# Kernel optimization log

Measured on AMD Instinct MI355X. Metric: run time of the kernel, lower is better.

The kernel has to match this reference:

```python
"""Hybrid parallel-branch diffusion backbone trunk (DEPTH layers) over latent tokens with an un-noised context prefix.

Inputs:
  x      (BATCH, SEQ, D_MODEL)     noisy latent tokens (raster order over a grid of width GRID_W)
  c      (BATCH, D_MODEL)          per-sample conditioning vector (timestep + pooled condition)
  ctx    (BATCH, CTX_LEN, D_MODEL) context tokens (prefix of the same trunk)
  c_ctx  (D_MODEL,)                learned constant conditioning for context tokens
  per-layer weights stacked on a leading DEPTH axis.
Output:
  (BATCH, SEQ, D_MODEL) latent stream after DEPTH layers.

Each layer: sandwich-normed adaLN-modulated token-mixing sub-layer made of four parallel
branches (bidirectional multi-scale retention, 2-D Fourier mixing, chunked spatial-gating MLP,
short gated convolution) fed by one combined input projection, merged by per-channel sigmoid
gates and one output projection; then a sandwich-normed adaLN-modulated SwiGLU FFN.
"""
import jax, jax.numpy as jnp
from jax import lax

D_MODEL = 2048
BATCH = 8
SEQ = 4096
DEPTH = 4

CTX_LEN = 256
GRID_W = 64
MIX_W = 512
N_BRANCH = 4
GROUP_DIM = 128
N_GROUPS = MIX_W // GROUP_DIM
RET_CHUNK = 128
SGU_CHUNK = 128
CONV_W = 3
D_FF = -(-8 * D_MODEL // (3 * 256)) * 256
ROPE_BASE = 10000.0
RET_DECAY_EXP0 = 5
EPS = 1e-6

Q_OFF = 0
K_OFF = MIX_W
V_OFF = 2 * MIX_W
G_OFF = 3 * MIX_W
F_OFF = 4 * MIX_W
U_OFF = 5 * MIX_W
SC_OFF = 7 * MIX_W
GATE_OFF = 10 * MIX_W
IN_W = GATE_OFF + N_BRANCH * D_MODEL


def rmsnorm(x, g):
    xf = x.astype(jnp.float32)
    y = xf * lax.rsqrt(jnp.mean(xf * xf, axis=-1, keepdims=True) + EPS)
    return (y * g.astype(jnp.float32)).astype(x.dtype)


def group_rms(z):
    zf = z.astype(jnp.float32)
    return zf * lax.rsqrt(jnp.mean(zf * zf, axis=-1, keepdims=True) + EPS)


def modulate(h, shift, scale):
    return h * (1 + scale) + shift


def adaln(cond, w, b):
    m = jax.nn.silu(cond) @ w + b
    return jnp.split(m, 6, axis=-1)


def _rotate(x, pos):
    n = x.shape[-1]
    freqs = ROPE_BASE ** (-jnp.arange(0, n, 2, dtype=jnp.float32) / n)
    ang = pos.astype(jnp.float32)[:, None] * freqs[None, :]
    cos = jnp.cos(ang)[:, None, :].astype(x.dtype)
    sin = jnp.sin(ang)[:, None, :].astype(x.dtype)
    x1, x2 = x[..., : n // 2], x[..., n // 2:]
    return jnp.concatenate([x1 * cos - x2 * sin, x1 * sin + x2 * cos], axis=-1)


def rope_2d(x):
    L = x.shape[1]
    t = jnp.arange(L)
    h = x.shape[-1] // 2
    return jnp.concatenate([_rotate(x[..., :h], t // GRID_W), _rotate(x[..., h:], t % GRID_W)], axis=-1)


def retention_scan(q, k, v, log_g, s0):
    """Chunkwise-recurrent retention in the forward order. q,k,v (B,L,H,d) f32; log_g (H,); s0 (B,H,d,d)."""
    Bsz, L, H, d = q.shape
    C = RET_CHUNK
    n = L // C
    lg = log_g.astype(jnp.float32)
    qc = q.reshape(Bsz, n, C, H, d)
    kc = k.reshape(Bsz, n, C, H, d)
    vc = v.reshape(Bsz, n, C, H, d)
    i = jnp.arange(C, dtype=jnp.float32)
    rel = i[:, None] - i[None, :]
    decay = jnp.where(rel >= 0, jnp.exp(lg[:, None, None] * jnp.maximum(rel, 0.0)[None]), 0.0)
    scores = jnp.einsum('bnihd,bnjhd->bnhij', qc, kc) * decay[None, None]
    inner = jnp.einsum('bnhij,bnjhd->bnihd', scores, vc)
    k_w = jnp.exp(lg[None, :] * (C - 1 - i)[:, None])
    ds = jnp.einsum('bnjhd,bnjhe->nbhde', kc * k_w[None, None, :, :, None], vc)
    chunk_decay = jnp.exp(lg * C)[None, :, None, None]

    def step(s, ds_n):
        return chunk_decay * s + ds_n, s

    _, s_prev = lax.scan(step, s0.astype(jnp.float32), ds)
    q_w = jnp.exp(lg[None, :] * (i + 1)[:, None])
    cross = jnp.einsum('bnihd,nbhde->bnihe', qc * q_w[None, None, :, :, None], s_prev)
    return (inner + cross).reshape(Bsz, L, H, d)


def retention_state(k, v, log_g):
    """Final forward-order retention state after a whole sequence: sum_m gamma^(L-1-m) k_m v_m^T."""
    L = k.shape[1]
    lg = log_g.astype(jnp.float32)
    w = jnp.exp(lg[None, :] * (L - 1 - jnp.arange(L, dtype=jnp.float32))[:, None])
    return jnp.einsum('blhd,blhe->bhde', k * w[None, :, :, None], v)


def bidir_retention(q, k, v, log_g2, s0_f, s0_b):
    fwd = retention_scan(q, k, v, log_g2[0], s0_f)
    bwd = retention_scan(jnp.flip(q, 1), jnp.flip(k, 1), jnp.flip(v, 1), log_g2[1], s0_b)
    return fwd + jnp.flip(bwd, 1)


def ctx_states(kv, log_g2):
    Bsz, L, _ = kv.shape
    k = kv[..., :MIX_W].astype(jnp.float32).reshape(Bsz, L, N_GROUPS, GROUP_DIM) * GROUP_DIM ** -0.5
    v = kv[..., MIX_W:].astype(jnp.float32).reshape(Bsz, L, N_GROUPS, GROUP_DIM)
    s_f = retention_state(k, v, log_g2[0])
    s_b = retention_state(jnp.flip(k, 1), jnp.flip(v, 1), log_g2[1])
    return s_f, s_b


def fourier_mix(z):
    Bsz, L, _ = z.shape
    zg = z.astype(jnp.float32).reshape(Bsz, L, N_GROUPS, GROUP_DIM)
    y = jnp.fft.fftn(zg, axes=(1, 3), norm="ortho").real
    return y.reshape(Bsz, L, MIX_W).astype(z.dtype)


def spatial_gating(z, w_s, b_s):
    Bsz, L, _ = z.shape
    z = jax.nn.gelu(z)
    u, v = z[..., :MIX_W], z[..., MIX_W:]
    vg = v.astype(jnp.float32).reshape(Bsz, L // SGU_CHUNK, SGU_CHUNK, N_GROUPS, GROUP_DIM)
    mu = jnp.mean(vg, axis=-1, keepdims=True)
    var = jnp.mean(jnp.square(vg - mu), axis=-1, keepdims=True)
    vg = (vg - mu) * lax.rsqrt(var + EPS)
    s = jnp.einsum('bnpgc,gqp->bnqgc', vg, w_s.astype(jnp.float32)) \
        + jnp.transpose(b_s.astype(jnp.float32))[None, None, :, :, None]
    return (u.astype(jnp.float32) * s.reshape(Bsz, L, MIX_W)).astype(z.dtype)


def conv3(y, w):
    C = y.shape[-1]
    return lax.conv_general_dilated(y, w[:, None, :].astype(y.dtype), window_strides=(1,),
                                    padding=((CONV_W // 2, CONV_W // 2),),
                                    dimension_numbers=('NWC', 'WIO', 'NWC'), feature_group_count=C)


def short_conv_mix(z, w, is_latent):
    Bsz, L, _ = z.shape
    b, cg, xv = z[..., :MIX_W], z[..., MIX_W:2 * MIX_W], z[..., 2 * MIX_W:]
    y = cg * xv
    if is_latent:
        rows = L // GRID_W
        y = conv3(y.reshape(Bsz * rows, GRID_W, MIX_W), w).reshape(Bsz, L, MIX_W)
    else:
        y = conv3(y, w)
    return b * y


def token_mix(proj, log_g2, conv_w, sgu_w, sgu_b, w_branch, w_out, s0_f, s0_b, is_latent):
    Bsz, L, _ = proj.shape
    heads = lambda z: z.astype(jnp.float32).reshape(Bsz, L, N_GROUPS, GROUP_DIM)
    q = heads(proj[..., Q_OFF:Q_OFF + MIX_W])
    k = heads(proj[..., K_OFF:K_OFF + MIX_W]) * GROUP_DIM ** -0.5
    v = heads(proj[..., V_OFF:V_OFF + MIX_W])
    g = proj[..., G_OFF:G_OFF + MIX_W]
    if is_latent:
        q, k = rope_2d(q), rope_2d(k)
    ret = bidir_retention(q, k, v, log_g2, s0_f, s0_b)
    y_a = jax.nn.silu(g) * group_rms(ret).reshape(Bsz, L, MIX_W).astype(g.dtype)
    y_b = fourier_mix(proj[..., F_OFF:F_OFF + MIX_W])
    y_c = spatial_gating(proj[..., U_OFF:U_OFF + 2 * MIX_W], sgu_w, sgu_b)
    y_d = short_conv_mix(proj[..., SC_OFF:SC_OFF + 3 * MIX_W], conv_w, is_latent)
    branches = jnp.stack([y_a, y_b, y_c, y_d], axis=2).astype(proj.dtype)
    gates = jax.nn.sigmoid(proj[..., GATE_OFF:].reshape(Bsz, L, N_BRANCH, D_MODEL))
    merged = jnp.sum(gates * jnp.einsum('blnm,nmd->blnd', branches, w_branch), axis=2)
    return merged @ w_out


def swiglu(h, w1, w2):
    a = h @ w1
    return (jax.nn.silu(a[..., :D_FF]) * a[..., D_FF:]) @ w2


def setup_inputs(seed: int = 0) -> dict:
    key = jax.random.key(seed)
    ks = jax.random.split(key, 16)
    f32 = jnp.float32
    nrm = lambda k, s: jax.random.normal(k, s, f32)
    base_lg = jnp.log1p(-jnp.exp2(-(RET_DECAY_EXP0 + jnp.arange(N_GROUPS, dtype=f32))))
    return {
        "x": nrm(ks[0], (BATCH, SEQ, D_MODEL)),
        "c": nrm(ks[1], (BATCH, D_MODEL)),
        "ctx": nrm(ks[2], (BATCH, CTX_LEN, D_MODEL)),
        "c_ctx": nrm(ks[3], (D_MODEL,)),
        "ada_w": nrm(ks[4], (DEPTH, D_MODEL, 6 * D_MODEL)) * (0.5 * D_MODEL ** -0.5),
        "ada_b": nrm(ks[5], (DEPTH, 6 * D_MODEL)) * 0.01,
        "norm_g": 1.0 + 0.02 * nrm(ks[6], (DEPTH, 4, D_MODEL)),
        "w_in": nrm(ks[7], (DEPTH, D_MODEL, IN_W)) * D_MODEL ** -0.5,
        "ret_log_decay": base_lg[None, None, :] * (1.0 + 0.05 * nrm(ks[8], (DEPTH, 2, N_GROUPS))),
        "conv_w": nrm(ks[9], (DEPTH, CONV_W, MIX_W)) * CONV_W ** -0.5,
        "sgu_w": nrm(ks[10], (DEPTH, N_GROUPS, SGU_CHUNK, SGU_CHUNK)) * SGU_CHUNK ** -0.5,
        "sgu_b": 0.02 * nrm(ks[11], (DEPTH, N_GROUPS, SGU_CHUNK)),
        "w_branch": nrm(ks[12], (DEPTH, N_BRANCH, MIX_W, D_MODEL)) * MIX_W ** -0.5,
        "w_out": nrm(ks[13], (DEPTH, D_MODEL, D_MODEL)) * D_MODEL ** -0.5,
        "ffn_w_in": nrm(ks[14], (DEPTH, D_MODEL, 2 * D_FF)) * D_MODEL ** -0.5,
        "ffn_w_out": nrm(ks[15], (DEPTH, D_FF, D_MODEL)) * D_FF ** -0.5,
    }


def reference(x, c, ctx, c_ctx, ada_w, ada_b, norm_g, w_in, ret_log_decay, conv_w, sgu_w, sgu_b,
              w_branch, w_out, ffn_w_in, ffn_w_out):
    for l in range(DEPTH):
        last = l == DEPTH - 1
        sx1, cx1, gx1, sx2, cx2, gx2 = [m[:, None, :] for m in adaln(c, ada_w[l], ada_b[l])]
        sc1, cc1, gc1, sc2, cc2, gc2 = adaln(c_ctx, ada_w[l], ada_b[l])

        hc = modulate(rmsnorm(ctx, norm_g[l, 0]), sc1, cc1)
        if last:
            kv_c = hc @ w_in[l][:, K_OFF:V_OFF + MIX_W]
        else:
            proj_c = hc @ w_in[l]
            kv_c = proj_c[..., K_OFF:V_OFF + MIX_W]
        s_f, s_b = ctx_states(kv_c, ret_log_decay[l])

        hx = modulate(rmsnorm(x, norm_g[l, 0]), sx1, cx1)
        mix_x = token_mix(hx @ w_in[l], ret_log_decay[l], conv_w[l], sgu_w[l], sgu_b[l],
                          w_branch[l], w_out[l], s_f, s_b, True)
        x = x + gx1 * rmsnorm(mix_x, norm_g[l, 1])
        hx = modulate(rmsnorm(x, norm_g[l, 2]), sx2, cx2)
        x = x + gx2 * rmsnorm(swiglu(hx, ffn_w_in[l], ffn_w_out[l]), norm_g[l, 3])

        if not last:
            zero_s = jnp.zeros_like(s_f)
            mix_c = token_mix(proj_c, ret_log_decay[l], conv_w[l], sgu_w[l], sgu_b[l],
                              w_branch[l], w_out[l], zero_s, zero_s, False)
            ctx = ctx + gc1 * rmsnorm(mix_c, norm_g[l, 1])
            hc = modulate(rmsnorm(ctx, norm_g[l, 2]), sc2, cc2)
            ctx = ctx + gc2 * rmsnorm(swiglu(hc, ffn_w_in[l], ffn_w_out[l]), norm_g[l, 3])
    return x
```

## Files before the change

kernel.hip:

```cpp
#include <hip/hip_runtime.h>
#include <cstdio>
#include <cstdint>

#ifndef PROBE_REP
#define PROBE_REP 0
#endif
#ifndef MK_PER_PHASE_LAUNCH
#define MK_PER_PHASE_LAUNCH 0
#endif

namespace pg8 {
#define PG8_LAS __attribute__((address_space(3)))
typedef unsigned short bf16_t;
typedef short bf16x8 __attribute__((ext_vector_type(8)));
typedef float f32x4 __attribute__((ext_vector_type(4)));
typedef unsigned u32x4 __attribute__((ext_vector_type(4)));
typedef int i32x4 __attribute__((ext_vector_type(4)));
constexpr int BM = 256, BK = 64, HALF = 128, HTB = HALF * BK * 2, STAGE_BYTES = 8 * HTB, NXCD = 8, WGM = 8;

__host__ __device__ __forceinline__ int lds_byte(int r, int c) { const int st = (r >> 4) * 2 + (c >> 5), rr = r & 15, cc = c & 31, ob = rr * 64 + cc * 2; return st * 1024 + (ob ^ (((ob >> 9) & 1) << 5)); }
__host__ __device__ __forceinline__ void stage_rc(int b, int& R, int& C) { const int st = b / 1024, sb = b % 1024, swz = sb ^ (((sb >> 9) & 1) << 5); R = (st >> 1) * 16 + swz / 64; C = (st & 1) * 32 + (swz % 64) / 2; }
__host__ __device__ __forceinline__ int perm32(int rho) { const int n = rho >> 4, i = rho & 15; return 8 * (i >> 2) + 4 * n + (i & 3); }

struct Unit { int row0, col0, z, nt; const char* a; const char* b; };
// ... 445 lines not shown
            u32x4 gw[4][2];
#pragma unroll
            for (int m = 0; m < 4; ++m)
#pragma unroll
                for (int bj = 0; bj < 2; ++bj) gw[m][bj] = *(const u32x4*)(gbase + ((ai * 4 + m) * 2 + bj) * 512);
#pragma unroll
            for (int m = 0; m < 4; ++m)
#pragma unroll
                for (int bj = 0; bj < 2; ++bj) { const u32x4 g = gw[m][bj];
                    const f32x4 s0 = (f32x4){bflo(g.x), bfhi(g.x), bflo(g.y), bfhi(g.y)}, s1 = (f32x4){bflo(g.z), bfhi(g.z), bflo(g.w), bfhi(g.w)};
                    *(u32x4*)((char*)M + ablk(rowb + ai * 128 + m * 16, colb + bj * 128, DM)) = pack8(acc[ai][bj][m][0] * s0, acc[ai][bj][m][1] * s1); }
        }
        return false;
    }
};

template <int NN> struct TileSched {
    int nlat, ntot, cpn0, G, c, nt, ksplit, colbase, kstepB, kstepA; const char* A; const char* B; size_t at, bt;
    __device__ __forceinline__ void init(int cpn0_, int cnN, int G_, int c_, const void* A_, size_t at_, const void* B_, size_t bt_, int nt_, int ksplit_ = 1, int colbase_ = 0, int kstepB_ = 128, int kstepA_ = 128) {
        kstepA = kstepA_; kstepB = kstepB_; colbase = colbase_; nlat = 128 * NN; ntot = nlat + 8 * cnN * ksplit_; cpn0 = cpn0_; G = G_; c = c_; A = (const char*)A_; B = (const char*)B_; at = at_; bt = bt_; nt = nt_; ksplit = ksplit_; }
    __device__ __forceinline__ bool next(int i, Unit& u) const {
        const int L = i * G + c; if (L >= ntot) return false; int pm, pn; size_t koff = 0, koffB = 0; u.z = 0; u.nt = nt;
        if (L < nlat) pg8::map_tile<128, NN>(L, pm, pn);
        else if (ksplit == 1) { const int r = L - nlat; pm = 128 + (r & 7); pn = cpn0 + (r >> 3); }
        else { const int r = L - nlat, ks = r & 3, tl = r >> 2; pm = 128 + (tl & 7); pn = cpn0 + (tl >> 3); u.nt = nt >> 2; u.z = 1 + ks; koff = (size_t)ks * (nt >> 2) * kstepA; koffB = (size_t)ks * (nt >> 2) * kstepB; }
        u.row0 = pm * 256; u.col0 = colbase + pn * 256; u.a = A + (size_t)pm * at + koff; u.b = B + (size_t)pn * bt + koffB; return true; }
};
struct YSched {
    int nM, ntiles, G, c; const char* A; const char* B;
    __device__ __forceinline__ bool next(int i, Unit& u) const {
        const int j = i >> 2, n = i & 3, T = j * G + c; if (T >= ntiles) return false; int pm, pn;
        if (G == 256) { const int x = c & 7, lc = c >> 3; pn = lc & 7; pm = (j < 4) ? 32 * j + 4 * x + (lc >> 3) : 128 + x; }
        else { pn = T & 7; pm = T >> 3; }
        u.row0 = pm * 256; u.col0 = pn * 256; u.z = n; u.nt = MIXW / 64; u.a = A + ((size_t)n * RT * MIXW + (size_t)pm * 256 * MIXW) * 2; u.b = B + ((size_t)(n * DM + pn * 256) * MIXW) * 2; return true; }
};
struct DftSchedL {
    int G, c; const char* A; const char* B;
    __device__ __forceinline__ bool next(int i, Unit& u) const {
        const int L = i * G + c; if (L >= 256) return false;
        const int x = L & 7, li = L >> 3, pm = 4 * (x & 3) + (li & 3), bn = li >> 2, b = 4 * (x >> 2) + (bn >> 1), pn = bn & 1;
        u.row0 = b * SEQ + pm * 256; u.col0 = pn * 256; u.z = 0; u.nt = 4096 / 64; u.a = A + (size_t)pm * 256 * 4096 * 2; u.b = B + ((size_t)(b * 512 + pn * 256) * 4096) * 2; return true; }
};
struct DftSchedC {
    int G, c; const char* A; const char* B;
    __device__ __forceinline__ bool next(int i, Unit& u) const {
        const int L = i * G + c; if (L >= 16) return false; const int b = L >> 1, pn = L & 1;
        u.row0 = RL + b * CTXL; u.col0 = pn * 256; u.z = 0; u.nt = 512 / 64; u.a = A; u.b = B + ((size_t)(b * 512 + pn * 256) * 512) * 2; return true; }
};

struct Frame {
    LAS unsigned char* lds; int tid, lane, wave, G, c;
    unsigned char* ws; const float* in[16]; float* out;
};
__device__ __forceinline__ float wave_sum(float v) {
#pragma unroll
    for (int o = 1; o < 64; o <<= 1) v += __shfl_xor(v, o);
    return v;
}
__device__ __forceinline__ int chunk_row(int b, int ci) { return ci < 2 ? RL + b * CTXL + ci * 128 : b * SEQ + (ci - 2) * 128; }
__device__ __forceinline__ void decode_item(int it, bool lat_only, int& b, int& h, int& ci) {
    if (lat_only) { b = it >> 7; const int r = it & 127; h = r >> 5; ci = 2 + (r & 31); }
    else { b = it / 136; const int r = it % 136; h = r / NCH; ci = r % NCH; }
}

__device__ __forceinline__ int dst_row(int kind, int n) {
    if (kind == 0 && n < GATE_OFF) { int c = n; if (n < 2 * MIXW) { const int i = n & 127, hh = i >> 6, ii = i & 63, e = ii >> 5, j = ii & 31; c = (n & ~127) + 64 * hh + 2 * j + e; }
        return (c & ~255) + 128 * ((c >> 5) & 1) + 32 * ((c >> 6) & 3) + (c & 31); }
    if (kind == 0) {
        if (n >= GATE_OFF) { const int gc = n - GATE_OFF, gn = gc >> 11, d = gc & (DM - 1), pg = d >> 6, dl = d & 63, fq = 2 * ((dl >> 2) & 1) + ((dl >> 3) & 1);
            return GATE_OFF + 256 * pg + 128 * (gn >> 1) + 32 * (dl >> 4) + 8 * fq + 4 * (gn & 1) + (dl & 3); }
        return n; }
    if (kind == 3) return (n & ~255) + 128 * ((n >> 5) & 1) + 32 * ((n >> 6) & 3) + (n & 31);
    if (kind == 2) { if (n < DFF) return 256 * (n >> 7) + (n & 127); const int m = n - DFF; return 256 * (m >> 7) + 128 + (m & 127); }
    return n;
}
__device__ __forceinline__ size_t blk_off(int n, int kb, int kbytes) {
    const int q = n & 31, s = (n & ~31) + 16 * ((q >> 2) & 1) + 4 * (q >> 3) + (q & 3);
    return ((size_t)(s >> 4) * (kbytes >> 6) + (kb >> 6)) * 1024 + (s & 15) * 64 + (kb & 63);
}
__device__ __forceinline__ void cv_load_tile(const float* W, int N, int k0, int n0, LAS float* scr, int lane) {
// ... 83 lines not shown
        for (int e = 0; e < 8; ++e) { const int t = tb + e; v[e] = !sn ? ct[(k * t) & 4095] : (t == 0 ? ct[(k * 2048) & 4095] : ct[(k * t + 1024) & 4095]); }
        u32x4 o; o.x = pk2(v[0], v[1]); o.y = pk2(v[2], v[3]); o.z = pk2(v[4], v[5]); o.w = pk2(v[6], v[7]);
        *(u32x4*)(dl + (size_t)k * 4096 + j8) = o; }
    bf16* dm = (bf16*)(F.ws + WS_TAB + 65536);
    for (int idx = gt; idx < 256 * 128; idx += NGT) { const int cp = idx >> 7, c = idx & 127; const int m = (c * (cp & 127)) & 127; dm[idx] = (bf16)f2bf(ct[(m * 32 + (cp >= 128 ? 3072 : 0)) & 4095]); }
    bf16* dc = (bf16*)(F.ws + WS_DFTC);
    for (int idx = gt; idx < 256 * 64; idx += NGT) { const int k = idx >> 6, t8 = (idx & 63) * 8; const int tb = t8 & 255, ph = (t8 >= 256) ? 1024 : 0;
        float v[8];
#pragma unroll
        for (int e = 0; e < 8; ++e) v[e] = ct[((((k * (tb + e)) & 255) << 4) + ph) & 4095];
        u32x4 o; o.x = pk2(v[0], v[1]); o.y = pk2(v[2], v[3]); o.z = pk2(v[4], v[5]); o.w = pk2(v[6], v[7]);
        *(u32x4*)(dc + (size_t)k * 512 + t8) = o; }
}
__device__ __forceinline__ void p0b_body(Frame& F) {
    const int gt = F.c * NTHR + F.tid, NGT = F.G * NTHR;
    const float* modp = (const float*)(F.ws + WS_MODP); float* mod = (float*)(F.ws + WS_MOD);
    for (int idx = gt; idx < DEPTH * NCOND * ADAW; idx += NGT) { const int n = idx % ADAW, lj = idx / ADAW, j = lj % NCOND, l = lj / NCOND;
        float s = F.in[5][l * ADAW + n];
#pragma unroll
        for (int ks = 0; ks < 8; ++ks) s += modp[((size_t)((l * 8 + ks) * NCOND + j)) * ADAW + n];
        mod[idx] = s; }
}

struct RowPass {
    const float* xl_in; const float* xc_in; float* xl_out; float* xc_out;
    const bf16* Y;
    const float* gy; int gate_off;
    const float* gx; int shift_off, scale_off; int lnext;
    int l; bool do_ctx; bf16* HX;
    unsigned char* HX8;
    const float* part;
    const bf16* Y0; const float* gy0; int gate0_off;
};
__device__ __forceinline__ void row_block(Frame& F, const RowPass& P, int row0, int nrows, int cond, const float* xin, float* xout, int xrow0) {
    LAS float* V = (LAS float*)F.lds;
    const float* mod = (const float*)(F.ws + WS_MOD);
    const bool pre = P.Y0 != nullptr && row0 < RL;
    __syncthreads();
    for (int i = F.tid; i < DM; i += NTHR) {
        V[i] = P.Y ? mod[((size_t)(P.l * NCOND + cond)) * ADAW + P.gate_off + i] * P.gy[i] : 0.f;
        if (pre) V[3 * DM + i] = mod[((size_t)(P.l * NCOND + cond)) * ADAW + P.gate0_off + i] * P.gy0[i];
        if (P.lnext >= 0) { const float* mn = mod + ((size_t)(P.lnext * NCOND + cond)) * ADAW; V[DM + i] = P.gx[i] * (1.f + mn[P.scale_off + i]); V[2 * DM + i] = mn[P.shift_off + i]; }
    }
    __syncthreads();
    for (int rr = F.wave; rr < nrows; rr += NWAVES) {
        const int row = row0 + rr; const size_t xo = (size_t)(row - xrow0) * DM;
        f32x4 xv[8];
#pragma unroll
        for (int j = 0; j < 8; ++j) xv[j] = *(const f32x4*)(xin + xo + j * 256 + 4 * F.lane);
        if (pre) {
            f32x4 yv[8]; float ss = 0.f;
#pragma unroll
            for (int j = 0; j < 8; ++j) { const u32x2 yw = *(const u32x2*)(P.Y0 + (size_t)row * DM + j * 256 + 4 * F.lane); yv[j] = (f32x4){bflo(yw.x), bfhi(yw.x), bflo(yw.y), bfhi(yw.y)}; }
#pragma unroll
            for (int j = 0; j < 8; ++j) ss += (yv[j][0] * yv[j][0] + yv[j][1] * yv[j][1]) + (yv[j][2] * yv[j][2] + yv[j][3] * yv[j][3]);
            const float rstd = __builtin_amdgcn_rsqf(wave_sum(ss) * (1.f / DM) + EPS);
#pragma unroll
            for (int j = 0; j < 8; ++j) { const f32x4 va = *(const LAS f32x4*)(V + 3 * DM + j * 256 + 4 * F.lane); xv[j] += va * (yv[j] * rstd); }
        }
        if (P.Y) {
            f32x4 yv[8]; float ss = 0.f;
            if (P.part && row >= RL) {
#pragma unroll
                for (int j = 0; j < 8; ++j) { const float* pp = P.part + (size_t)(row - RL) * DM + j * 256 + 4 * F.lane;
                    yv[j] = (*(const f32x4*)pp + *(const f32x4*)(pp + (size_t)RC * DM)) + (*(const f32x4*)(pp + (size_t)2 * RC * DM) + *(const f32x4*)(pp + (size_t)3 * RC * DM)); }
            } else {
#pragma unroll
                for (int j = 0; j < 8; ++j) { const u32x2 yw = *(const u32x2*)(P.Y + (size_t)row * DM + j * 256 + 4 * F.lane); yv[j] = (f32x4){bflo(yw.x), bfhi(yw.x), bflo(yw.y), bfhi(yw.y)}; }
            }
#pragma unroll
            for (int j = 0; j < 8; ++j) ss += (yv[j][0] * yv[j][0] + yv[j][1] * yv[j][1]) + (yv[j][2] * yv[j][2] + yv[j][3] * yv[j][3]);
            const float rstd = __builtin_amdgcn_rsqf(wave_sum(ss) * (1.f / DM) + EPS);
#pragma unroll
            for (int j = 0; j < 8; ++j) { const f32x4 va = *(const LAS f32x4*)(V + j * 256 + 4 * F.lane);
                xv[j] += va * (yv[j] * rstd);
                if (xout) *(f32x4*)(xout + xo + j * 256 + 4 * F.lane) = xv[j]; }
        }
        if (P.lnext >= 0) {
            float ss = 0.f;
#pragma unroll
            for (int j = 0; j < 8; ++j) ss += (xv[j][0] * xv[j][0] + xv[j][1] * xv[j][1]) + (xv[j][2] * xv[j][2] + xv[j][3] * xv[j][3]);
            const float rstd = __builtin_amdgcn_rsqf(wave_sum(ss) * (1.f / DM) + EPS);
#pragma unroll
            for (int j = 0; j < 8; ++j) { const f32x4 vb = *(const LAS f32x4*)(V + DM + j * 256 + 4 * F.lane), vc = *(const LAS f32x4*)(V + 2 * DM + j * 256 + 4 * F.lane);
                const f32x4 h = xv[j] * rstd * vb + vc; u32x2 o; o.x = pk2(h[0], h[1]); o.y = pk2(h[2], h[3]);
                *(u32x2*)(P.HX + (size_t)row * DM + j * 256 + 4 * F.lane) = o;
                if (P.HX8) { unsigned w8 = 0u; w8 = __builtin_amdgcn_cvt_pk_fp8_f32(h[0], h[1], w8, false); w8 = __builtin_amdgcn_cvt_pk_fp8_f32(h[2], h[3], w8, true); *(unsigned*)(P.HX8 + (size_t)row * DM + j * 256 + 4 * F.lane) = w8; } }
        }
    }
}
__device__ __forceinline__ void row_pass(Frame& F, const RowPass& P) {
    for (int blk = F.c; blk < RL / 128; blk += F.G) row_block(F, P, blk * 128, 128, (blk * 128) / SEQ, P.xl_in, P.xl_out, 0);
    if (P.do_ctx) for (int blk = F.c; blk < RC / 8; blk += F.G) row_block(F, P, RL + blk * 8, 8, NB, P.xc_in, P.xc_out, RL);
    __syncthreads();
}

__device__ __forceinline__ void conv_body(Frame& F, int l, int nrows) {
    const bf16* P = (const bf16*)(F.ws + WS_PROJ); bf16* BR = (bf16*)(F.ws + WS_BUFB); const float* cw = F.in[9] + (size_t)l * 3 * MIXW;
    const int gt = F.c * NTHR + F.tid, NGT = F.G * NTHR;
    for (int idx = gt; idx < nrows * 64; idx += NGT) {
        const int r = idx >> 6, c8 = (idx & 63) * 8; bool hl, hr;
        if (r < RL) { const int col = r & 63; hl = col > 0; hr = col < 63; } else { const int t = (r - RL) & (CTXL - 1); hl = t > 0; hr = t < CTXL - 1; }
        const bf16* pr = P + (size_t)r * INW;
        float y[3][8];
#pragma unroll
        for (int k = 0; k < 3; ++k) { const bool ok = (k == 1) || (k == 0 ? hl : hr);
            if (ok) { const bf16* q = pr + (ptrdiff_t)(k - 1) * INW; const u32x4 cwd = *(const u32x4*)(q + SCC_OFF + c8), xw = *(const u32x4*)(q + SCX_OFF + c8);
                y[k][0] = bflo(cwd.x) * bflo(xw.x); y[k][1] = bfhi(cwd.x) * bfhi(xw.x); y[k][2] = bflo(cwd.y) * bflo(xw.y); y[k][3] = bfhi(cwd.y) * bfhi(xw.y);
                y[k][4] = bflo(cwd.z) * bflo(xw.z); y[k][5] = bfhi(cwd.z) * bfhi(xw.z); y[k][6] = bflo(cwd.w) * bflo(xw.w); y[k][7] = bfhi(cwd.w) * bfhi(xw.w); }
            else {
#pragma unroll
                for (int e = 0; e < 8; ++e) y[k][e] = 0.f; } }
        const u32x4 bw = *(const u32x4*)(pr + SCB_OFF + c8);
        const float bv[8] = {bflo(bw.x), bfhi(bw.x), bflo(bw.y), bfhi(bw.y), bflo(bw.z), bfhi(bw.z), bflo(bw.w), bfhi(bw.w)};
        float o[8];
#pragma unroll
        for (int e = 0; e < 8; ++e) o[e] = bv[e] * (cw[c8 + e] * y[0][e] + cw[MIXW + c8 + e] * y[1][e] + cw[2 * MIXW + c8 + e] * y[2][e]);
        u32x4 ow; ow.x = pk2(o[0], o[1]); ow.y = pk2(o[2], o[3]); ow.z = pk2(o[4], o[5]); ow.w = pk2(o[6], o[7]);
        *(u32x4*)(BR + (size_t)3 * RT * MIXW + (size_t)r * MIXW + c8) = ow;
    }
}
__device__ __forceinline__ void scan_body(Frame& F, int l) {
    const bf16* DS = (const bf16*)(F.ws + WS_BUFA); bf16* ST = (bf16*)(F.ws + WS_ST);
    const int gt = F.c * NTHR + F.tid, NGT = F.G * NTHR;
    for (int idx = gt; idx < NB * NGRP * 2 * (GD * GD / 4); idx += NGT) {
        const int e4 = (idx & (GD * GD / 4 - 1)) * 4, bhd = __builtin_amdgcn_readfirstlane(idx >> 12), dir = bhd & 1, h = (bhd >> 1) & 3;
        const float cd = __expf(F.in[8][(l * 2 + dir) * NGRP + h] * 128.f);
        const size_t base = (size_t)bhd * NCH * (GD * GD);
        f32x4 s = (f32x4){0.f, 0.f, 0.f, 0.f};
#pragma unroll
        for (int hb = 0; hb < 1; ++hb) {
            u32x2 dw[NCH];
#pragma unroll
            for (int k = 0; k < NCH; ++k) { const int st = k, ci = (dir == 0) ? st : (st < 2 ? 1 - st : NCH + 1 - st); dw[k] = *(const u32x2*)(DS + base + (size_t)ci * (GD * GD) + e4); }
#pragma unroll
            for (int k = 0; k < NCH; ++k) {
                const int st = k, ci = (dir == 0) ? st : (st < 2 ? 1 - st : NCH + 1 - st);
                u32x2 o; o.x = pk2(s[0], s[1]); o.y = pk2(s[2], s[3]); *(u32x2*)(ST + base + (size_t)ci * (GD * GD) + e4) = o;
                const f32x4 d = (f32x4){bflo(dw[k].x), bfhi(dw[k].x), bflo(dw[k].y), bfhi(dw[k].y)};
                s = s * cd + d;
            }
        }
    }
}

typedef short s16x4 __attribute__((ext_vector_type(4)));
typedef short bf16x8 __attribute__((ext_vector_type(8)));
__device__ __forceinline__ unsigned lds_addr(const LAS void* p) { return (unsigned)(size_t)p; }
template <int PITCH> __device__ __forceinline__ void load_tile_p(LAS bf16* dst, const bf16* src, size_t ld, int tid) {
#pragma unroll
    for (int i = 0; i < 4; ++i) { const int idx = tid + 512 * i, row = idx >> 4, ch = idx & 15;
        const u32x4 v = *(const u32x4*)(src + (size_t)row * ld + ch * 8); *(LAS u32x4*)(dst + row * PITCH + ch * 8) = v; }
// ... 52 lines not shown
    {
        const unsigned va = lds_addr(VS) + (unsigned)((4 * g + q4) * 288 + p4 * 8);
#pragma unroll
        for (int jb = 0; jb < 4; ++jb) { s16x4 lo[8], hi[8]; tr_frags8<16 * 288>(lo, hi, va + jb * 32 * 288);
#pragma unroll
            for (int e = 0; e < 8; ++e) o[e] = MFMA16(FRAG8(lo, hi, e), pf[jb], o[e]); }
        const unsigned sa = lds_addr(SF) + (unsigned)((8 * g + q4) * 288 + p4 * 8);
#pragma unroll
        for (int ks = 0; ks < 4; ++ks) { s16x4 lo[8], hi[8]; tr_frags8<4 * 288>(lo, hi, sa + ks * 32 * 288);
#pragma unroll
            for (int e = 0; e < 8; ++e) cf[e] = MFMA16(FRAG8(lo, hi, e), qf[ks], cf[e]); }
    }
    __syncthreads();
    {
        const unsigned sa = lds_addr(SB) + (unsigned)((8 * g + q4) * 288 + p4 * 8);
#pragma unroll
        for (int ks = 0; ks < 4; ++ks) { s16x4 lo[8], hi[8]; tr_frags8<4 * 288>(lo, hi, sa + ks * 32 * 288);
#pragma unroll
            for (int e = 0; e < 8; ++e) cb[e] = MFMA16(FRAG8(lo, hi, e), qf[ks], cb[e]); }
    }
    bf16* BR = (bf16*)(F.ws + WS_BUFB);
    {
        const int i = 16 * w + n; const float wf = __expf(lgf * (float)(i + 1)), wb = __expf(lgb * (float)(128 - i));
        float ss = 0.f;
#pragma unroll
        for (int e = 0; e < 8; ++e) { o[e] = o[e] + wf * cf[e] + wb * cb[e]; ss += (o[e][0] * o[e][0] + o[e][1] * o[e][1]) + (o[e][2] * o[e][2] + o[e][3] * o[e][3]); }
        ss += __shfl_xor(ss, 16); ss += __shfl_xor(ss, 32);
        const float rstd = __builtin_amdgcn_rsqf(ss * (1.f / GD) + EPS); const size_t row = (size_t)(row0 + i);
        u32x2 gw[8];
#pragma unroll
        for (int e = 0; e < 8; ++e) gw[e] = *(const u32x2*)(P + row * INW + G_OFF + h * GD + 16 * e + 4 * g);
#pragma unroll
        for (int e = 0; e < 8; ++e) { u32x2 ov; ov.x = pk2(bflo(gw[e].x) * o[e][0] * rstd, bfhi(gw[e].x) * o[e][1] * rstd); ov.y = pk2(bflo(gw[e].y) * o[e][2] * rstd, bfhi(gw[e].y) * o[e][3] * rstd);
            *(u32x2*)(BR + row * MIXW + h * GD + 16 * e + 4 * g) = ov; }
    }
}

constexpr int DFTM_LDS = 0, ZS_LDS = 69632;
__device__ __forceinline__ void chdft_stage_m(Frame& F) {
    const bf16* M = (const bf16*)(F.ws + WS_TAB + 65536); LAS bf16* MS = (LAS bf16*)(F.lds + DFTM_LDS);
    __syncthreads();
#pragma unroll
    for (int i = 0; i < 8; ++i) { const int idx = F.tid + 512 * i, row = idx >> 4, ch = idx & 15; *(LAS u32x4*)(MS + row * 136 + ch * 8) = *(const u32x4*)(M + row * GD + ch * 8); }
    __syncthreads();
}
constexpr int ZP_LDS = 69632, ZM_LDS = 69632 + 34816, SPC_LDS = 69632 + 2 * 34816;
__device__ __forceinline__ void chdft_ctx_item(Frame& F, int r) {
    const int b = r >> 3, g_ = (r >> 1) & 3, ci = r & 1;
    const bf16* P = (const bf16*)(F.ws + WS_PROJ); const int row0 = chunk_row(b, ci);
    LAS bf16* MS = (LAS bf16*)(F.lds + DFTM_LDS); LAS bf16* ZS = (LAS bf16*)(F.lds + ZS_LDS);
    int tid_ = F.tid; asm volatile("" : "+v"(tid_));
    __syncthreads();
    load_tile_p<136>(ZS, P + (size_t)row0 * INW + F_OFF + g_ * GD, INW, tid_);
    __syncthreads();
    const int lane = tid_ & 63, w = F.wave, g = lane >> 4, n = lane & 15;
    bf16x8 zf[4];
#pragma unroll
    for (int ks = 0; ks < 4; ++ks) zf[ks] = *(const LAS bf16x8*)(ZS + (16 * w + n) * 136 + 32 * ks + 8 * g);
    const int t0 = ci * 128, T = CTXL;
    bf16* Z = (bf16*)(F.ws + WS_ZCT) + (size_t)NB * 512 * 8192;
#pragma unroll
    for (int half = 0; half < 2; ++half) {
        f32x4 acc[8];
#pragma unroll
        for (int ct = 0; ct < 8; ++ct) { acc[ct] = (f32x4){0.f, 0.f, 0.f, 0.f};
#pragma unroll
            for (int ks = 0; ks < 4; ++ks) { const bf16x8 mf = *(const LAS bf16x8*)(MS + (128 * half + 16 * ct + n) * 136 + 32 * ks + 8 * g); acc[ct] = MFMA16(zf[ks], mf, acc[ct]); } }
// ... 86 lines not shown
    const int p = tid_ >> 2, qd = tid_ & 3;
    float x[32];
#pragma unroll
    for (int i = 0; i < 4; ++i) { const u32x4 w = R.v[i]; x[8 * i] = bflo(w.x); x[8 * i + 1] = bfhi(w.x); x[8 * i + 2] = bflo(w.y); x[8 * i + 3] = bfhi(w.y); x[8 * i + 4] = bflo(w.z); x[8 * i + 5] = bfhi(w.z); x[8 * i + 6] = bflo(w.w); x[8 * i + 7] = bfhi(w.w); }
    float s = 0.f;
#pragma unroll
    for (int i = 0; i < 32; ++i) s += x[i];
    s += __shfl_xor(s, 1); s += __shfl_xor(s, 2); const float mu = s * (1.f / GD); float q = 0.f;
#pragma unroll
    for (int i = 0; i < 32; ++i) { x[i] -= mu; q += x[i] * x[i]; }
    q += __shfl_xor(q, 1); q += __shfl_xor(q, 2); const float rstd = __builtin_amdgcn_rsqf(q * (1.f / GD) + EPS);
#pragma unroll
    for (int i = 0; i < 4; ++i) { u32x4 o; o.x = pk2(x[8 * i] * rstd, x[8 * i + 1] * rstd); o.y = pk2(x[8 * i + 2] * rstd, x[8 * i + 3] * rstd); o.z = pk2(x[8 * i + 4] * rstd, x[8 * i + 5] * rstd); o.w = pk2(x[8 * i + 6] * rstd, x[8 * i + 7] * rstd);
        *(LAS u32x4*)(VN + p * 144 + qd * 32 + 8 * i) = o; }
}
__device__ __forceinline__ void sgu_compute(Frame& F, int l, int it, bool lat_only, const u32x2 (&uw)[8]) {
    int b, g_, ci; sgu_decode(it, lat_only, b, g_, ci);
    int lane_ = F.lane; asm volatile("" : "+v"(lane_));
    LAS bf16* WSM = (LAS bf16*)F.lds; LAS bf16* VN = (LAS bf16*)(F.lds + 34816);
    const int lane = lane_, w = F.wave, g = lane >> 4, n = lane & 15, q4 = n >> 2, p4 = n & 3;
    f32x4 acc[8];
#pragma unroll
    for (int e = 0; e < 8; ++e) acc[e] = (f32x4){0.f, 0.f, 0.f, 0.f};
    const unsigned va = lds_addr(VN) + (unsigned)((8 * g + q4) * 288 + p4 * 8);
#pragma unroll
    for (int ks = 0; ks < 4; ++ks) { const bf16x8 wf = *(const LAS bf16x8*)(WSM + (16 * w + n) * 136 + 32 * ks + 8 * g);
        s16x4 lo[8], hi[8]; tr_frags8<4 * 288>(lo, hi, va + ks * 32 * 288);
#pragma unroll
        for (int e = 0; e < 8; ++e) acc[e] = MFMA16(FRAG8(lo, hi, e), wf, acc[e]); }
    bf16* BR = (bf16*)(F.ws + WS_BUFB);
    const int q = 16 * w + n; const float bs = F.in[11][(l * NGRP + g_) * GD + q]; const size_t row = (size_t)(chunk_row(b, ci) + q);
#pragma unroll
    for (int e = 0; e < 8; ++e) { u32x2 ov; ov.x = pk2(bflo(uw[e].x) * (acc[e][0] + bs), bfhi(uw[e].x) * (acc[e][1] + bs)); ov.y = pk2(bflo(uw[e].y) * (acc[e][2] + bs), bfhi(uw[e].y) * (acc[e][3] + bs));
        *(u32x2*)(BR + (size_t)2 * RT * MIXW + row * MIXW + g_ * GD + 16 * e + 4 * g) = ov; }
}
__device__ __forceinline__ void sgu_pipeline(Frame& F, int l, bool lat_only) {
    const int nit_all = lat_only ? 1024 : 1088;
    SguRegs R; int it = (F.c + 64) % F.G, wg = -1; if (it < nit_all) sgu_load(F, it, lat_only, R);
    while (it < nit_all) {
        __syncthreads();
        if ((it & 3) != wg) { wg = it & 3; sgu_stage_w(F, l, wg); }
        sgu_stage(F, R);
        u32x2 uw[8];
#pragma unroll
        for (int e = 0; e < 8; ++e) uw[e] = R.u[e];
        __syncthreads();
        const int nit = it + F.G; if (nit < nit_all) sgu_load(F, nit, lat_only, R);
        sgu_compute(F, l, it, lat_only, uw); it = nit;
    }
}
struct CdRegs { u32x4 a[4], m[4]; };
__device__ __forceinline__ void cd_load(Frame& F, int it, CdRegs& R) {
    const int b = it >> 6, g_ = (it >> 4) & 3, t0 = 128 * (it & 15);
    int tid_ = F.tid; asm volatile("" : "+v"(tid_));
    const bf16* P = (const bf16*)(F.ws + WS_PROJ) + (size_t)(b * SEQ) * INW + F_OFF + g_ * GD;
#pragma unroll
    for (int i = 0; i < 4; ++i) { const int idx = tid_ + 512 * i, row = idx >> 4, ch = idx & 15; const int t = t0 + row;
        R.a[i] = *(const u32x4*)(P + (size_t)t * INW + ch * 8);
        R.m[i] = (u32x4){0u, 0u, 0u, 0u}; if (t > 0) R.m[i] = *(const u32x4*)(P + (size_t)(SEQ - t) * INW + ch * 8); }
}
__device__ __forceinline__ void cd_stage(Frame& F, int it, const CdRegs& R) {
    const int b = it >> 6, g_ = (it >> 4) & 3, np = it & 15;
    int tid_ = F.tid; asm volatile("" : "+v"(tid_));
    LAS bf16* MS = (LAS bf16*)(F.lds + DFTM_LDS); LAS bf16* ZP = (LAS bf16*)(F.lds + ZP_LDS); LAS bf16* ZM = (LAS bf16*)(F.lds + ZM_LDS); LAS float* SPC = (LAS float*)(F.lds + SPC_LDS);
#pragma unroll
    for (int i = 0; i < 4; ++i) { const int idx = tid_ + 512 * i, row = idx >> 4, ch = idx & 15; const u32x4 a = R.a[i], m = R.m[i];
        u32x4 sp, sm;
// ... 83 lines not shown
    PH_END;
    if (PH_ON) REPS(0) { REP_SYNC(0); PH_TID; RowPass P{}; P.xl_in = F.in[0]; P.xc_in = F.in[2]; P.xl_out = nullptr; P.xc_out = nullptr; P.Y = nullptr; P.gy = nullptr; P.gate_off = 0;
        P.gx = normg + 0 * DM; P.shift_off = 0; P.scale_off = DM; P.lnext = 0; P.l = 0; P.do_ctx = true; P.HX = BUFA; P.HX8 = F.ws + WS_HX8; row_pass(F, P); }
    PH_END;

    for (int l = 0; l < DEPTH; ++l) {
        const bool last = (l == DEPTH - 1);
        if (PH_ON) REPS(1) { REP_SYNC(1); PH_TID;
            {
                pg8::Gemm g{DM, DM, DM}; TileSched<GATE_OFF / 256> S; S.init(last ? 2 : 0, last ? 4 : GATE_OFF / 256, F.G, F.c, BUFA, (size_t)256 * DM * 2, WIN, (size_t)256 * DM * 2, DM / 64);
                EpiProj E{PROJ, (const float*)(F.ws + WS_TAB), 1.f};
                pg8::gemm_phase<EpiProj, TileSched<GATE_OFF / 256>, true, true, false, false, true>(ring, g, S, E, F.wave); }
            {
                pg8::Gemm g{DM / 2, DM / 2, DM / 2}; TileSched<(INW - GATE_OFF) / 256> S; S.init(0, last ? 0 : (INW - GATE_OFF) / 256, F.G, F.c, F.ws + WS_HX8, (size_t)256 * DM, F.ws + WS_WIN + (size_t)GATE_OFF * DM * 2, (size_t)256 * DM, DM / 128, 1, GATE_OFF);
                EpiProj E{PROJ, (const float*)(F.ws + WS_TAB), 0.015625f};
                pg8::gemm_phase<EpiProj, TileSched<(INW - GATE_OFF) / 256>, true, true, false, true, true>(ring, g, S, E, F.wave); }
            if (l == 0 && F.G == 256 && F.c >= 160) convert_weights(F, 0, CV_WIN, CV_WIN + 4 * CV_BR1 + CV_WO, 160, 96); }
        PH_END;
        if (PH_ON) REPS(2) { REP_SYNC(2); PH_TID;
            const int nmix = last ? 1024 : 1088;
            (void)nmix;
            ds_pipeline(F, l);
            sgu_pipeline(F, l, last);
            chdft_stage_m(F);
            cd_pipeline(F);
            if (!last) for (int it = (F.c + 192) % F.G; it < 64; it += F.G) chdft_ctx_item(F, it);
            conv_body(F, l, last ? RL : RT);
            __syncthreads();
        }
        PH_END;
        if (PH_ON) REPS(3) { REP_SYNC(3); PH_TID;
            scan_body(F, l);
            if (!last) { pg8::Gemm g{512, 512, 512}; DftSchedC S{F.G, F.c, (const char*)(F.ws + WS_DFTC), (const char*)(F.ws + WS_ZCT + 64 * MiB)};
                EpiPlain E{BUFB + (size_t)RT * MIXW, MIXW, 0.005524271728019903f, nullptr};
                pg8::gemm_phase<EpiPlain, DftSchedC, false, true>(ring, g, S, E, F.wave); }
            { pg8::Gemm g{4096, 4096, 4096}; DftSchedL S{F.G, F.c, (const char*)(F.ws + WS_DFTL), (const char*)(F.ws + WS_ZCT)};
                EpiPlain E{BUFB + (size_t)RT * MIXW, MIXW, 0.001381067932004976f, nullptr};
                pg8::gemm_phase<EpiPlain, DftSchedL, false, true>(ring, g, S, E, F.wave); }
        }
        PH_END;
        if (PH_ON) REPS(4) { REP_SYNC(4); PH_TID; const int nmix = last ? 1024 : 1088; for (int it = (F.c + 192) % F.G; it < nmix; it += F.G) ret_item_mfma(F, l, it, last); __syncthreads(); }
        PH_END;
        if (PH_ON) REPS(5) { REP_SYNC(5); PH_TID; pg8::Gemm g{MIXW, MIXW, MIXW}; const int nM = last ? 128 : 136; YSched S{nM, nM * 8, F.G, F.c, (const char*)BUFB, (const char*)WBR};
            EpiMerge E{PROJ, BUFA};
            pg8::gemm_phase<EpiMerge, YSched, true, true, false, false, true>(ring, g, S, E, F.wave);
            if (!last && F.G == 256 && F.c >= 64) convert_weights(F, l + 1, 0, CV_WIN, 64, 192);
            if (l == 0 && F.G == 256 && F.c >= 64) convert_weights(F, 0, CV_WIN + 4 * CV_BR1 + CV_WO, CV_WIN + 4 * CV_BR1 + CV_WO + CV_W1, 64, 192); }
        PH_END;
        if (PH_ON) REPS(6) { REP_SYNC(6); PH_TID; pg8::Gemm g{DM, DM, DM}; TileSched<8> S; S.init(0, last ? 0 : 8, F.G, F.c, BUFA, (size_t)256 * DM * 2, WOUT, (size_t)256 * DM * 2, DM / 64, 4, 0, 2048, 2048);
            EpiPlainFL E{BUFB, DM, 1.f, (float*)(F.ws + WS_ZCT)};
            pg8::gemm_phase<EpiPlainFL, TileSched<8>, true, true, false, false, true, true>(ring, g, S, E, F.wave); }
        PH_END;
        if (PH_ON) { PH_TID; RowPass P{}; P.xl_in = (l == 0) ? F.in[0] : (const float*)F.out; P.xc_in = (l == 0) ? F.in[2] : (const float*)XC; P.xl_out = nullptr; P.xc_out = XC; P.Y = BUFB;
            P.gy = normg + (size_t)(l * 4 + 1) * DM; P.gate_off = 2 * DM; P.gx = normg + (size_t)(l * 4 + 2) * DM; P.shift_off = 3 * DM; P.scale_off = 4 * DM; P.lnext = l; P.l = l; P.do_ctx = !last; P.HX = BUFA; P.part = (const float*)(F.ws + WS_ZCT);
            row_pass(F, P); }
        PH_END;
        if (PH_ON) REPS(8) { REP_SYNC(8); PH_TID; pg8::Gemm g{DM, DM, DM}; TileSched<2 * DFF / 256> S; S.init(0, last ? 0 : 2 * DFF / 256, F.G, F.c, BUFA, (size_t)256 * DM * 2, W1, (size_t)256 * DM * 2, DM / 64);
            EpiSwiglu E{PROJ};
            pg8::gemm_phase<EpiSwiglu, TileSched<2 * DFF / 256>, true, true, false, false, true>(ring, g, S, E, F.wave);
            if (l == 0 && F.G == 256 && F.c >= 96) convert_weights(F, 0, CV_WIN + 4 * CV_BR1 + CV_WO + CV_W1, CV_TOTAL, 96, 160);
            if (!last && F.G == 256 && F.c >= 96) convert_weights(F, l + 1, CV_WIN, CV_WIN + 4 * CV_BR1 + CV_WO, 96, 160); }
        PH_END;
        if (PH_ON) REPS(9) { REP_SYNC(9); PH_TID; pg8::Gemm g{DFF, DFF, DFF}; TileSched<8> S; S.init(0, last ? 0 : 8, F.G, F.c, PROJ, (size_t)256 * DFF * 2, W2, (size_t)256 * DFF * 2, DFF / 64, 4, 0, 2048, 2048);
            EpiPlainFL E{BUFA, DM, 1.f, (float*)(F.ws + WS_ZCT)};
            pg8::gemm_phase<EpiPlainFL, TileSched<8>, true, true, false, false, true, true>(ring, g, S, E, F.wave); }
        PH_END;
        if (PH_ON) { PH_TID; RowPass P{}; P.xl_in = (l == 0) ? F.in[0] : (const float*)F.out; P.xc_in = XC; P.xl_out = F.out; P.xc_out = XC; P.Y = BUFA;
            P.Y0 = BUFB; P.gy0 = normg + (size_t)(l * 4 + 1) * DM; P.gate0_off = 2 * DM;
            P.gy = normg + (size_t)(l * 4 + 3) * DM; P.gate_off = 5 * DM; P.gx = last ? nullptr : normg + (size_t)((l + 1) * 4 + 0) * DM; P.shift_off = 0; P.scale_off = DM; P.lnext = last ? -1 : l + 1; P.l = l; P.do_ctx = !last; P.HX = BUFA; P.HX8 = F.ws + WS_HX8; P.part = (const float*)(F.ws + WS_ZCT);
            row_pass(F, P);
            if (!last) convert_weights(F, l + 1, F.G == 256 ? CV_WIN + 4 * CV_BR1 + CV_WO : 0, CV_TOTAL, 0, F.G); }
        if (!last) PH_END; else PH_END_LAST;
    }
#undef PH_ON
#undef PH_END
#undef PH_END_LAST
// ... 41 lines not shown
```

Before: 16.80 ms.

## Interleave branch outputs row-major and prefetch next row in row pass

The four branch outputs (retention, Fourier, SGU, conv) now go into one row-major buffer with a 2048-wide stride and per-branch column offsets, instead of four separate planes. The branch-merge GEMM reads its A operand with the wider row stride. The latent row pass is also templated to software-prefetch the next row's x and Y values into registers while the current row is processed, hiding global load latency. In exchange, row-block register use rises and the A-operand reads in the merge GEMM become strided.

```diff
diff --git a/kernel.hip b/kernel.hip
--- a/kernel.hip
+++ b/kernel.hip
@@ -501,20 +501,20 @@
         const int j = i >> 2, n = i & 3, T = j * G + c; if (T >= ntiles) return false; int pm, pn;
         if (G == 256) { const int x = c & 7, lc = c >> 3; pn = lc & 7; pm = (j < 4) ? 32 * j + 4 * x + (lc >> 3) : 128 + x; }
         else { pn = T & 7; pm = T >> 3; }
-        u.row0 = pm * 256; u.col0 = pn * 256; u.z = n; u.nt = MIXW / 64; u.a = A + ((size_t)n * RT * MIXW + (size_t)pm * 256 * MIXW) * 2; u.b = B + ((size_t)(n * DM + pn * 256) * MIXW) * 2; return true; }
+        u.row0 = pm * 256; u.col0 = pn * 256; u.z = n; u.nt = MIXW / 64; u.a = A + ((size_t)pm * 256 * DM + n * MIXW) * 2; u.b = B + ((size_t)(n * DM + pn * 256) * MIXW) * 2; return true; }
 };
 struct DftSchedL {
     int G, c; const char* A; const char* B;
     __device__ __forceinline__ bool next(int i, Unit& u) const {
         const int L = i * G + c; if (L >= 256) return false;
         const int x = L & 7, li = L >> 3, pm = 4 * (x & 3) + (li & 3), bn = li >> 2, b = 4 * (x >> 2) + (bn >> 1), pn = bn & 1;
-        u.row0 = b * SEQ + pm * 256; u.col0 = pn * 256; u.z = 0; u.nt = 4096 / 64; u.a = A + (size_t)pm * 256 * 4096 * 2; u.b = B + ((size_t)(b * 512 + pn * 256) * 4096) * 2; return true; }
+        u.row0 = b * SEQ + pm * 256; u.col0 = MIXW + pn * 256; u.z = 0; u.nt = 4096 / 64; u.a = A + (size_t)pm * 256 * 4096 * 2; u.b = B + ((size_t)(b * 512 + pn * 256) * 4096) * 2; return true; }
 };
 struct DftSchedC {
     int G, c; const char* A; const char* B;
     __device__ __forceinline__ bool next(int i, Unit& u) const {
         const int L = i * G + c; if (L >= 16) return false; const int b = L >> 1, pn = L & 1;
-        u.row0 = RL + b * CTXL; u.col0 = pn * 256; u.z = 0; u.nt = 512 / 64; u.a = A; u.b = B + ((size_t)(b * 512 + pn * 256) * 512) * 2; return true; }
+        u.row0 = RL + b * CTXL; u.col0 = MIXW + pn * 256; u.z = 0; u.nt = 512 / 64; u.a = A; u.b = B + ((size_t)(b * 512 + pn * 256) * 512) * 2; return true; }
 };
 
 struct Frame {
@@ -664,7 +664,7 @@
     const float* part;
     const bf16* Y0; const float* gy0; int gate0_off;
 };
-__device__ __forceinline__ void row_block(Frame& F, const RowPass& P, int row0, int nrows, int cond, const float* xin, float* xout, int xrow0) {
+template <bool PF> __device__ __forceinline__ void row_block(Frame& F, const RowPass& P, int row0, int nrows, int cond, const float* xin, float* xout, int xrow0) {
     LAS float* V = (LAS float*)F.lds;
     const float* mod = (const float*)(F.ws + WS_MOD);
     const bool pre = P.Y0 != nullptr && row0 < RL;
@@ -675,11 +675,20 @@
         if (P.lnext >= 0) { const float* mn = mod + ((size_t)(P.lnext * NCOND + cond)) * ADAW; V[DM + i] = P.gx[i] * (1.f + mn[P.scale_off + i]); V[2 * DM + i] = mn[P.shift_off + i]; }
     }
     __syncthreads();
+    const bool ypl = P.Y != nullptr && !(P.part && row0 >= RL);
+    f32x4 xn[8]; u32x2 yn[8];
+#pragma unroll
+    for (int j = 0; j < 8; ++j) { xn[j] = (f32x4){0.f, 0.f, 0.f, 0.f}; yn[j] = (u32x2){0u, 0u}; }
+#define RB_LOAD(rw) do { const int rw_ = __builtin_amdgcn_readfirstlane(rw); const size_t xo_ = (size_t)(rw_ - xrow0) * DM; \
+        _Pragma("unroll") for (int j = 0; j < 8; ++j) xn[j] = *(const f32x4*)(xin + xo_ + j * 256 + 4 * F.lane); \
+        if (ypl) { _Pragma("unroll") for (int j = 0; j < 8; ++j) yn[j] = *(const u32x2*)(P.Y + (size_t)rw_ * DM + j * 256 + 4 * F.lane); } } while (0)
+    if (PF) { if (F.wave < nrows) RB_LOAD(row0 + F.wave); }
     for (int rr = F.wave; rr < nrows; rr += NWAVES) {
         const int row = row0 + rr; const size_t xo = (size_t)(row - xrow0) * DM;
+        if (!PF) RB_LOAD(row);
         f32x4 xv[8];
 #pragma unroll
-        for (int j = 0; j < 8; ++j) xv[j] = *(const f32x4*)(xin + xo + j * 256 + 4 * F.lane);
+        for (int j = 0; j < 8; ++j) xv[j] = xn[j];
         if (pre) {
             f32x4 yv[8]; float ss = 0.f;
 #pragma unroll
@@ -698,16 +707,17 @@
                     yv[j] = (*(const f32x4*)pp + *(const f32x4*)(pp + (size_t)RC * DM)) + (*(const f32x4*)(pp + (size_t)2 * RC * DM) + *(const f32x4*)(pp + (size_t)3 * RC * DM)); }
             } else {
 #pragma unroll
-                for (int j = 0; j < 8; ++j) { const u32x2 yw = *(const u32x2*)(P.Y + (size_t)row * DM + j * 256 + 4 * F.lane); yv[j] = (f32x4){bflo(yw.x), bfhi(yw.x), bflo(yw.y), bfhi(yw.y)}; }
+                for (int j = 0; j < 8; ++j) { const u32x2 yw = yn[j]; yv[j] = (f32x4){bflo(yw.x), bfhi(yw.x), bflo(yw.y), bfhi(yw.y)}; }
             }
 #pragma unroll
             for (int j = 0; j < 8; ++j) ss += (yv[j][0] * yv[j][0] + yv[j][1] * yv[j][1]) + (yv[j][2] * yv[j][2] + yv[j][3] * yv[j][3]);
             const float rstd = __builtin_amdgcn_rsqf(wave_sum(ss) * (1.f / DM) + EPS);
+            if (PF) { if (rr + NWAVES < nrows) RB_LOAD(row + NWAVES); }
 #pragma unroll
             for (int j = 0; j < 8; ++j) { const f32x4 va = *(const LAS f32x4*)(V + j * 256 + 4 * F.lane);
                 xv[j] += va * (yv[j] * rstd);
                 if (xout) *(f32x4*)(xout + xo + j * 256 + 4 * F.lane) = xv[j]; }
-        }
+        } else if (PF) { if (rr + NWAVES < nrows) RB_LOAD(row + NWAVES); }
         if (P.lnext >= 0) {
             float ss = 0.f;
 #pragma unroll
@@ -721,9 +731,10 @@
         }
     }
 }
+#undef RB_LOAD
 __device__ __forceinline__ void row_pass(Frame& F, const RowPass& P) {
-    for (int blk = F.c; blk < RL / 128; blk += F.G) row_block(F, P, blk * 128, 128, (blk * 128) / SEQ, P.xl_in, P.xl_out, 0);
-    if (P.do_ctx) for (int blk = F.c; blk < RC / 8; blk += F.G) row_block(F, P, RL + blk * 8, 8, NB, P.xc_in, P.xc_out, RL);
+    for (int blk = F.c; blk < RL / 128; blk += F.G) row_block<true>(F, P, blk * 128, 128, (blk * 128) / SEQ, P.xl_in, P.xl_out, 0);
+    if (P.do_ctx) for (int blk = F.c; blk < RC / 8; blk += F.G) row_block<false>(F, P, RL + blk * 8, 8, NB, P.xc_in, P.xc_out, RL);
     __syncthreads();
 }
 
@@ -749,7 +760,7 @@
 #pragma unroll
         for (int e = 0; e < 8; ++e) o[e] = bv[e] * (cw[c8 + e] * y[0][e] + cw[MIXW + c8 + e] * y[1][e] + cw[2 * MIXW + c8 + e] * y[2][e]);
         u32x4 ow; ow.x = pk2(o[0], o[1]); ow.y = pk2(o[2], o[3]); ow.z = pk2(o[4], o[5]); ow.w = pk2(o[6], o[7]);
-        *(u32x4*)(BR + (size_t)3 * RT * MIXW + (size_t)r * MIXW + c8) = ow;
+        *(u32x4*)(BR + (size_t)r * DM + 3 * MIXW + c8) = ow;
     }
 }
 __device__ __forceinline__ void scan_body(Frame& F, int l) {
@@ -868,7 +879,7 @@
         for (int e = 0; e < 8; ++e) gw[e] = *(const u32x2*)(P + row * INW + G_OFF + h * GD + 16 * e + 4 * g);
 #pragma unroll
         for (int e = 0; e < 8; ++e) { u32x2 ov; ov.x = pk2(bflo(gw[e].x) * o[e][0] * rstd, bfhi(gw[e].x) * o[e][1] * rstd); ov.y = pk2(bflo(gw[e].y) * o[e][2] * rstd, bfhi(gw[e].y) * o[e][3] * rstd);
-            *(u32x2*)(BR + row * MIXW + h * GD + 16 * e + 4 * g) = ov; }
+            *(u32x2*)(BR + row * DM + h * GD + 16 * e + 4 * g) = ov; }
     }
 }
 
@@ -1021,7 +1032,7 @@
     const int q = 16 * w + n; const float bs = F.in[11][(l * NGRP + g_) * GD + q]; const size_t row = (size_t)(chunk_row(b, ci) + q);
 #pragma unroll
     for (int e = 0; e < 8; ++e) { u32x2 ov; ov.x = pk2(bflo(uw[e].x) * (acc[e][0] + bs), bfhi(uw[e].x) * (acc[e][1] + bs)); ov.y = pk2(bflo(uw[e].y) * (acc[e][2] + bs), bfhi(uw[e].y) * (acc[e][3] + bs));
-        *(u32x2*)(BR + (size_t)2 * RT * MIXW + row * MIXW + g_ * GD + 16 * e + 4 * g) = ov; }
+        *(u32x2*)(BR + row * DM + 2 * MIXW + g_ * GD + 16 * e + 4 * g) = ov; }
 }
 __device__ __forceinline__ void sgu_pipeline(Frame& F, int l, bool lat_only) {
     const int nit_all = lat_only ? 1024 : 1088;
@@ -1171,16 +1182,16 @@
         if (PH_ON) REPS(3) { REP_SYNC(3); PH_TID;
             scan_body(F, l);
             if (!last) { pg8::Gemm g{512, 512, 512}; DftSchedC S{F.G, F.c, (const char*)(F.ws + WS_DFTC), (const char*)(F.ws + WS_ZCT + 64 * MiB)};
-                EpiPlain E{BUFB + (size_t)RT * MIXW, MIXW, 0.005524271728019903f, nullptr};
+                EpiPlain E{BUFB, DM, 0.005524271728019903f, nullptr};
                 pg8::gemm_phase<EpiPlain, DftSchedC, false, true>(ring, g, S, E, F.wave); }
             { pg8::Gemm g{4096, 4096, 4096}; DftSchedL S{F.G, F.c, (const char*)(F.ws + WS_DFTL), (const char*)(F.ws + WS_ZCT)};
-                EpiPlain E{BUFB + (size_t)RT * MIXW, MIXW, 0.001381067932004976f, nullptr};
+                EpiPlain E{BUFB, DM, 0.001381067932004976f, nullptr};
                 pg8::gemm_phase<EpiPlain, DftSchedL, false, true>(ring, g, S, E, F.wave); }
         }
         PH_END;
         if (PH_ON) REPS(4) { REP_SYNC(4); PH_TID; const int nmix = last ? 1024 : 1088; for (int it = (F.c + 192) % F.G; it < nmix; it += F.G) ret_item_mfma(F, l, it, last); __syncthreads(); }
         PH_END;
-        if (PH_ON) REPS(5) { REP_SYNC(5); PH_TID; pg8::Gemm g{MIXW, MIXW, MIXW}; const int nM = last ? 128 : 136; YSched S{nM, nM * 8, F.G, F.c, (const char*)BUFB, (const char*)WBR};
+        if (PH_ON) REPS(5) { REP_SYNC(5); PH_TID; pg8::Gemm g{DM, MIXW, MIXW}; const int nM = last ? 128 : 136; YSched S{nM, nM * 8, F.G, F.c, (const char*)BUFB, (const char*)WBR};
             EpiMerge E{PROJ, BUFA};
             pg8::gemm_phase<EpiMerge, YSched, true, true, false, false, true>(ring, g, S, E, F.wave);
             if (!last && F.G == 256 && F.c >= 64) convert_weights(F, l + 1, 0, CV_WIN, 64, 192);
```

Measured after the change: 16.80 ms, median of 2. Within noise of the previous version (-0.0%).
